# Kernel optimization log

Hardware: AMD Instinct MI355X
Metric: run time of the kernel (lower is better)

The kernel has to match this reference:

```python
"""Hybrid decoder trunk: DEPTH layers of parallel head groups (dilated sliding-window attention + HGRN2 gated linear recurrence), memory cross-attention and squared-ReLU MLP.

Inputs:  x (BATCH, SEQ, D_MODEL), mem (BATCH, N_MEM, D_MODEL), per-layer parameters stacked on a leading DEPTH axis.
Output:  (BATCH, SEQ, D_MODEL).
"""
import math
import jax, jax.numpy as jnp
from jax import lax
import numpy as np

D_MODEL = 1024
BATCH = 32
SEQ = 2048
DEPTH = 2

N_MEM = 256
EPS = 1e-6
NEG = -1e30
F_MIN = 1e-12
ATT_HEADS = 8
ATT_HEAD_DIM = 64
ATT_W = ATT_HEADS * ATT_HEAD_DIM
DILATED_PATTERNS = ((128, 1), (512, 4), (2048, 16))
BLK = 128
HG_HEADS = 4
HG_HEAD_DIM = 128
HG_W = HG_HEADS * HG_HEAD_DIM
HG_CHUNK = 32
MIX_W = ATT_W + HG_W
IN_W = 3 * ATT_W + 4 * HG_W
MEM_HEADS = 4
MEM_HEAD_DIM = D_MODEL // MEM_HEADS
D_FF = 4 * D_MODEL


def rms_norm(x, g):
    xf = x.astype(jnp.float32)
    y = xf * lax.rsqrt(jnp.mean(xf * xf, axis=-1, keepdims=True) + EPS)
    return (y * g.astype(jnp.float32)).astype(x.dtype)


def dilated_branch(q, k, v, window, dilation, slopes):
    """Causal dilated sliding window. q,k,v: (B,S,H,E) float32.
    Query t attends to t, t-d, t-2d, ... down to t-window. Keys are gathered by stride:
    positions with equal residue mod d form a subsequence on which the pattern is a
    banded window of window//d steps, swept in blocks of BLK queries (current + previous block of keys).
    Returns normalised output (B,S,H,E) and log-sum-exp (B,S,H)."""
    B_, S_, H_, E_ = q.shape
    steps = window // dilation
    L = S_ // dilation
    nb = -(-L // BLK)
    Lp = nb * BLK

    def split(t):
        t = t.reshape(B_, L, dilation, H_, E_).transpose(0, 2, 3, 1, 4)
        t = jnp.pad(t, ((0, 0), (0, 0), (0, 0), (0, Lp - L), (0, 0)))
        return t.reshape(B_, dilation, H_, nb, BLK, E_)

    def with_prev(t):
        prev = jnp.pad(t, ((0, 0), (0, 0), (0, 0), (1, 0), (0, 0), (0, 0)))[:, :, :, :-1]
        return jnp.concatenate([prev, t], axis=-2)

    qb = split(q)
    kx = with_prev(split(k))
    vx = with_prev(split(v))
    s = jnp.einsum('bdhnqe,bdhnke->bdhnqk', qb, kx) * (1.0 / math.sqrt(E_))
    qi = jnp.arange(BLK)[:, None]
    kj = jnp.arange(2 * BLK)[None, :]
    step = qi + BLK - kj
    blk = jnp.arange(nb)[:, None, None]
    valid = (step >= 0) & (step <= steps) & (blk * BLK + kj - BLK >= 0)
    bias = -slopes[:, None, None, None] * (step * dilation).astype(jnp.float32)[None, None]
    s = jnp.where(valid, s + bias, NEG)
    lse = jax.nn.logsumexp(s, axis=-1)
    p = jnp.where(valid, jnp.exp(s - lse[..., None]), 0.0)
    o = jnp.einsum('bdhnqk,bdhnke->bdhnqe', p, vx)
    o = o.reshape(B_, dilation, H_, Lp, E_)[:, :, :, :L].transpose(0, 3, 1, 2, 4).reshape(B_, S_, H_, E_)
    lse = lse.reshape(B_, dilation, H_, Lp)[..., :L].transpose(0, 3, 1, 2).reshape(B_, S_, H_)
    return o, lse


def hgrn2_recurrence(q, f_logit, i, lb):
    """HGRN2: f = lb + (1-lb) sigmoid(f_logit); S_t = diag(f_t) S_{t-1} + (1-f_t) i_t^T; o_t = S_t^T q_t.
    q, f_logit, i: (B,S,H,K); lb: (H,K). Chunkwise: exact intra-chunk pairwise decays, scan over chunks."""
    B_, S_, H_, K_ = q.shape
    q = jax.nn.silu(q.astype(jnp.float32))
    i = i.astype(jnp.float32)
    fl = f_logit.astype(jnp.float32)
    f = lb + (1.0 - lb) * jax.nn.sigmoid(fl)
    log_f = jnp.log(jnp.maximum(f, F_MIN))
    k = (1.0 - lb) * jax.nn.sigmoid(-fl)
    n = S_ // HG_CHUNK

    def chunks(t):
        return t.reshape(B_, n, HG_CHUNK, H_, K_).transpose(1, 0, 3, 2, 4)

    qc, kc, vc, gc = chunks(q), chunks(k), chunks(i), chunks(log_f)
    bc = jnp.cumsum(gc, axis=-2)
    causal = jnp.tril(jnp.ones((HG_CHUNK, HG_CHUNK), dtype=bool))[:, :, None]

    def step(state, inp):
        qt, kt, vt, bt = inp
        diff = bt[..., :, None, :] - bt[..., None, :, :]
        decay = jnp.where(causal, jnp.exp(jnp.where(causal, diff, 0.0)), 0.0)
        scores = jnp.einsum('bhtk,bhsk,bhtsk->bhts', qt, kt, decay)
        o = jnp.einsum('bhts,bhsv->bhtv', scores, vt) + jnp.einsum('bhtk,bhkv->bhtv', qt * jnp.exp(bt), state)
        b_last = bt[..., -1:, :]
        state = jnp.exp(b_last[..., 0, :])[..., None] * state + jnp.einsum('bhsk,bhsv->bhkv', kt * jnp.exp(b_last - bt), vt)
        return state, o

    state0 = jnp.zeros((B_, H_, K_, K_), jnp.float32)
    _, o = lax.scan(step, state0, (qc, kc, vc, bc))
    return o.transpose(1, 0, 3, 2, 4).reshape(B_, S_, H_, K_)


def setup_inputs(seed: int = 0) -> dict:
    key = jax.random.key(seed)
    ks = jax.random.split(key, 20)
    f32 = jnp.float32

    def w(k, shape, fan_in):
        return jax.random.normal(k, shape, f32) * fan_in ** -0.5

    def gain(k, shape):
        return 1.0 + 0.02 * jax.random.normal(k, shape, f32)

    return {
        "x": jax.random.normal(ks[0], (BATCH, SEQ, D_MODEL), f32),
        "mem": jax.random.normal(ks[1], (BATCH, N_MEM, D_MODEL), f32),
        "norm1_g": gain(ks[2], (DEPTH, D_MODEL)),
        "w_in": w(ks[3], (DEPTH, D_MODEL, IN_W), D_MODEL),
        "attn_qn_g": gain(ks[4], (DEPTH, ATT_HEAD_DIM)),
        "attn_kn_g": gain(ks[5], (DEPTH, ATT_HEAD_DIM)),
        "hg_lb": 0.1 * jax.random.normal(ks[6], (DEPTH, HG_W), f32),
        "hg_onorm_g": gain(ks[7], (DEPTH, HG_W)),
        "w_out": w(ks[8], (DEPTH, MIX_W, D_MODEL), MIX_W),
        "norm2_g": gain(ks[9], (DEPTH, D_MODEL)),
        "mem_norm_g": gain(ks[10], (DEPTH, D_MODEL)),
        "w_mq": w(ks[11], (DEPTH, D_MODEL, D_MODEL), D_MODEL),
        "w_mkv": w(ks[12], (DEPTH, D_MODEL, 2 * D_MODEL), D_MODEL),
        "mq_norm_g": gain(ks[13], (DEPTH, MEM_HEAD_DIM)),
        "mk_norm_g": gain(ks[14], (DEPTH, MEM_HEAD_DIM)),
        "w_mo": w(ks[15], (DEPTH, D_MODEL, D_MODEL), D_MODEL),
        "norm3_g": gain(ks[16], (DEPTH, D_MODEL)),
        "w_ff1": w(ks[17], (DEPTH, D_MODEL, D_FF), D_MODEL),
        "w_ff2": w(ks[18], (DEPTH, D_FF, D_MODEL), D_FF),
    }


def reference(x, mem, norm1_g, w_in, attn_qn_g, attn_kn_g, hg_lb, hg_onorm_g, w_out,
              norm2_g, mem_norm_g, w_mq, w_mkv, mq_norm_g, mk_norm_g, w_mo,
              norm3_g, w_ff1, w_ff2):
    B_, S_, _ = x.shape
    f32 = jnp.float32
    slopes = jnp.exp2(-8.0 / ATT_HEADS * jnp.arange(1, ATT_HEADS + 1, dtype=f32))
    p_lb = jax.nn.softmax(hg_lb.astype(f32), axis=0)
    lower_bounds = jnp.cumsum(p_lb, axis=0) - p_lb[0:1]
    cuts = np.cumsum([ATT_W, ATT_W, ATT_W, HG_W, HG_W, HG_W]).tolist()

    for l in range(DEPTH):
        h = rms_norm(x, norm1_g[l])
        z = h @ w_in[l]
        qa, ka, va, qh, fh, ih, gh = jnp.split(z, cuts, axis=-1)
        qa = rms_norm(qa.reshape(B_, S_, ATT_HEADS, ATT_HEAD_DIM), attn_qn_g[l]).astype(f32)
        ka = rms_norm(ka.reshape(B_, S_, ATT_HEADS, ATT_HEAD_DIM), attn_kn_g[l]).astype(f32)
        va = va.reshape(B_, S_, ATT_HEADS, ATT_HEAD_DIM).astype(f32)
        outs, lses = [], []
        for window, dilation in DILATED_PATTERNS:
            o_b, lse_b = dilated_branch(qa, ka, va, window, dilation, slopes)
            outs.append(o_b)
            lses.append(lse_b)
        wts = jax.nn.softmax(jnp.stack(lses, axis=0), axis=0)
        ya = jnp.sum(wts[..., None] * jnp.stack(outs, axis=0), axis=0).reshape(B_, S_, ATT_W)

        hs = (B_, S_, HG_HEADS, HG_HEAD_DIM)
        oh = hgrn2_recurrence(qh.reshape(hs), fh.reshape(hs), ih.reshape(hs),
                              lower_bounds[l].reshape(HG_HEADS, HG_HEAD_DIM))
        oh = rms_norm(oh, hg_onorm_g[l].reshape(HG_HEADS, HG_HEAD_DIM)).reshape(B_, S_, HG_W)
        yh = oh * jax.nn.silu(gh.astype(f32))

        y = jnp.concatenate([ya, yh], axis=-1).astype(x.dtype) @ w_out[l]
        x = x + y

        h = rms_norm(x, norm2_g[l])
        mn = rms_norm(mem, mem_norm_g[l])
        qm = rms_norm((h @ w_mq[l]).reshape(B_, S_, MEM_HEADS, MEM_HEAD_DIM), mq_norm_g[l]).astype(f32)
        km, vm = jnp.split(mn @ w_mkv[l], 2, axis=-1)
        km = rms_norm(km.reshape(B_, -1, MEM_HEADS, MEM_HEAD_DIM), mk_norm_g[l]).astype(f32)
        vm = vm.reshape(B_, -1, MEM_HEADS, MEM_HEAD_DIM).astype(f32)
        sm = jnp.einsum('bshe,bmhe->bhsm', qm, km) * (1.0 / math.sqrt(MEM_HEAD_DIM))
        pm = jax.nn.softmax(sm, axis=-1)
        om = jnp.einsum('bhsm,bmhe->bshe', pm, vm).reshape(B_, S_, D_MODEL)
        x = x + om.astype(x.dtype) @ w_mo[l]

        h = rms_norm(x, norm3_g[l])
        u = jnp.square(jax.nn.relu(h @ w_ff1[l]))
        x = x + u @ w_ff2[l]
    return x
```

## Files before the change

### kernel.hip

```cpp
#include <hip/hip_runtime.h>
#include <hip/hip_cooperative_groups.h>
#include <cstdio>
#include <cstdint>
namespace cg = cooperative_groups;
namespace pg8 {
#define PG8_LAS __attribute__((address_space(3)))
typedef unsigned short bf16_t;
typedef short bf16x8 __attribute__((ext_vector_type(8)));
typedef float f32x4 __attribute__((ext_vector_type(4)));
typedef unsigned u32x4 __attribute__((ext_vector_type(4)));
constexpr int BM = 256, BK = 64, HALF = 128, HTB = HALF * BK * 2  , STAGE_BYTES = 8 * HTB, NXCD = 8, WGM = 8;

__host__ __device__ __forceinline__ int lds_byte(int r, int c) { const int st = (r >> 4) * 2 + (c >> 5), rr = r & 15, cc = c & 31, ob = rr * 64 + cc * 2; return st * 1024 + (ob ^ (((ob >> 9) & 1) << 5)); }
__host__ __device__ __forceinline__ void stage_rc(int b, int& R, int& C) { const int st = b / 1024, sb = b % 1024, swz = sb ^ (((sb >> 9) & 1) << 5); R = (st >> 1) * 16 + swz / 64; C = (st & 1) * 32 + (swz % 64) / 2; }
__host__ __device__ __forceinline__ int perm32(int rho) { const int n = rho >> 4, i = rho & 15; return 8 * (i >> 2) + 4 * n + (i & 3); }

struct Unit { int pm, pn; };
struct Gemm { const bf16_t* A; const bf16_t* Bt; int M, N, K; };

struct StaticOrder {
    int nM, nN, nwg, G, c;
    __host__ __device__ void init(int M, int N, int G_, int c_) { nM = M / BM; nN = N / BM; nwg = nM * nN; G = G_; c = c_; }
    __host__ __device__ bool next(int i, Unit& u) const {
        const long L = (long)i * G + c; if (L >= nwg) return false;
        int wgid = (int)L; { const int q = nwg / NXCD, r = nwg % NXCD, xcd = wgid % NXCD, off = wgid / NXCD; wgid = (xcd < r ? xcd * (q + 1) : r * (q + 1) + (xcd - r) * q) + off; }
        const int nig = WGM * nN, gid = wgid / nig, fm = gid * WGM, gsz = (nM - fm) < WGM ? (nM - fm) : WGM;
        u.pm = fm + ((wgid % nig) % gsz); u.pn = (wgid % nig) / gsz; return true;
    }
    __device__ __forceinline__ void a_ready(const Unit&) const {}
    __device__ __forceinline__ void done(const Unit&) const {}
};

typedef float f32x2 __attribute__((ext_vector_type(2)));
typedef __bf16 bf16x2_t __attribute__((ext_vector_type(2)));
__device__ __forceinline__ unsigned cvt_pk_bf16(float lo, float hi) { f32x2 v = {lo, hi}; bf16x2_t b = __builtin_convertvector(v, bf16x2_t); return __builtin_bit_cast(unsigned, b); }
typedef unsigned u32x2 __attribute__((ext_vector_type(2)));
struct EpiDyn {
    static constexpr bool AFTER_DRAIN = false;
    int mode; bool perm;
    bf16_t* O; int ldc;
    const float* ssin; float* ssn; float* outf;
    __device__ __forceinline__ void operator()(const f32x4 (&acc)[2][2][4][2], const Unit& u, int wr, int wc, int fr, int fq) const {
        const int row0 = u.pm * BM + wr * 64 + fr; const int col0 = u.pn * BM + wc * 32 + 8 * fq;
        if (mode == 1) {
            const bool nx = ssn != nullptr, fin = outf != nullptr;
#pragma unroll
            for (int ai = 0; ai < 2; ++ai)
#pragma unroll
                for (int m = 0; m < 4; ++m) { const int row = row0 + ai * HALF + m * 16; bf16_t* rowp = O + (size_t)row * ldc + col0; float ssq = 0.f;
#pragma unroll
                    for (int bj = 0; bj < 2; ++bj) { const u32x4 bw = *(const u32x4*)(rowp + bj * HALF);
                        f32x4 v0 = acc[ai][bj][m][0], v1 = acc[ai][bj][m][1];
                        v0[0] += __builtin_bit_cast(float, bw.x << 16); v0[1] += __builtin_bit_cast(float, bw.x & 0xffff0000u); v0[2] += __builtin_bit_cast(float, bw.y << 16); v0[3] += __builtin_bit_cast(float, bw.y & 0xffff0000u);
                        v1[0] += __builtin_bit_cast(float, bw.z << 16); v1[1] += __builtin_bit_cast(float, bw.z & 0xffff0000u); v1[2] += __builtin_bit_cast(float, bw.w << 16); v1[3] += __builtin_bit_cast(float, bw.w & 0xffff0000u);
                        ssq += (v0[0] * v0[0] + v0[1] * v0[1]) + (v0[2] * v0[2] + v0[3] * v0[3]) + (v1[0] * v1[0] + v1[1] * v1[1]) + (v1[2] * v1[2] + v1[3] * v1[3]);
                        if (fin) { float* op = outf + (size_t)row * ldc + col0 + bj * HALF; *(f32x4*)op = v0; *(f32x4*)(op + 4) = v1; }
                        else { u32x4 w; w.x = cvt_pk_bf16(v0[0], v0[1]); w.y = cvt_pk_bf16(v0[2], v0[3]); w.z = cvt_pk_bf16(v1[0], v1[1]); w.w = cvt_pk_bf16(v1[2], v1[3]); *(u32x4*)(rowp + bj * HALF) = w; } }
                    if (nx) { ssq += __shfl_xor(ssq, 16); ssq += __shfl_xor(ssq, 32); if (fq == 0) (void)__hip_atomic_fetch_add(ssn + row, ssq, __ATOMIC_RELAXED, __HIP_MEMORY_SCOPE_AGENT); } }
        } else {
            const bool sq = (mode == 2), scl = ssin != nullptr;
#pragma unroll
            for (int ai = 0; ai < 2; ++ai)
#pragma unroll
                for (int m = 0; m < 4; ++m) { const int row = row0 + ai * HALF + m * 16; bf16_t* rowp = O + (size_t)row * ldc + col0;
                    const float sc = scl ? 1.0f / sqrtf(ssin[row] * (1.f / 1024.f) + 1e-6f) : 1.0f;
#pragma unroll
                    for (int bj = 0; bj < 2; ++bj) { f32x4 v0 = acc[ai][bj][m][0] * sc, v1 = acc[ai][bj][m][1] * sc;
                        if (sq) {
#pragma unroll
                            for (int e = 0; e < 4; ++e) { float a = v0[e] > 0.f ? v0[e] : 0.f; v0[e] = a * a; float b = v1[e] > 0.f ? v1[e] : 0.f; v1[e] = b * b; } }
                        u32x4 w; w.x = cvt_pk_bf16(v0[0], v0[1]); w.y = cvt_pk_bf16(v0[2], v0[3]); w.z = cvt_pk_bf16(v1[0], v1[1]); w.w = cvt_pk_bf16(v1[2], v1[3]);
                        *(u32x4*)(rowp + bj * HALF) = w; } }
        }
    }
};
template <class Epi, class Sched, bool ALIGN_EPI = false, bool SP2 = false>
__device__ __forceinline__ void gemm_phase(PG8_LAS unsigned char* lds, const Gemm g, const Sched& S, const Epi& E) {
    int tid_ = threadIdx.x; asm volatile("" : "+v"(tid_)); const int tid = tid_, wid = __builtin_amdgcn_readfirstlane(tid >> 6), lane = tid & 63, wr = wid >> 2, wc = wid & 3, fr = lane & 15, fq = lane >> 4;
    const int K = g.K, nt = K / BK;
    unsigned voffA[2], voffB[2];
#pragma unroll
    for (int i = 0; i < 2; ++i) { int R, C; stage_rc(tid * 16 + i * 8192, R, C); const int Rb = E.perm ? ((R & ~31) + perm32(R & 31)) : R;
        voffA[i] = (unsigned)(R * K + C) * 2u; voffB[i] = (unsigned)(Rb * K + C) * 2u; }
    const size_t kstep = (size_t)(BK * 2);
    const size_t hstep = (size_t)HALF * K * 2;
    const size_t tstep = 2 * hstep;
    const unsigned ldsw = (unsigned)wid * 1024u;
    const int aoff = lds_byte(wr * 64 + fr, fq * 8), boff = lds_byte(wc * 32 + fr, fq * 8);
#define PG8_SA(b, h) (((b) * 2 + (h)) * HTB)
#define PG8_SB(b, h) ((4 + (b) * 2 + (h)) * HTB)
#define PG8_STAGE(bufoff, gbase, voff) do { _Pragma("unroll") for (int _i = 0; _i < 2; ++_i) \
        __builtin_amdgcn_global_load_lds((const unsigned*)((const char*)(gbase) + (voff)[_i]), (PG8_LAS unsigned*)(lds + (bufoff) + ldsw + _i * 8192), 16, 0, 0); } while (0)
#define PG8_LDA(dst, b, h) do { _Pragma("unroll") for (int m = 0; m < 4; ++m) _Pragma("unroll") for (int k = 0; k < 2; ++k) dst[m][k] = *(const PG8_LAS bf16x8*)(lds + PG8_SA(b, h) + aoff + m * 2048 + k * 1024); } while (0)
#define PG8_LDB(dst, b, h) do { _Pragma("unroll") for (int n = 0; n < 2; ++n) _Pragma("unroll") for (int k = 0; k < 2; ++k) dst[n][k] = *(const PG8_LAS bf16x8*)(lds + PG8_SB(b, h) + boff + n * 2048 + k * 1024); } while (0)
#define PG8_MMA(ai, bj, At, Bt) do { __builtin_amdgcn_s_setprio(1); _Pragma("unroll") for (int m = 0; m < 4; ++m) _Pragma("unroll") for (int n = 0; n < 2; ++n) _Pragma("unroll") for (int k = 0; k < 2; ++k) \
        acc[ai][bj][m][n] = __builtin_amdgcn_mfma_f32_16x16x32_bf16(Bt[n][k], At[m][k], acc[ai][bj][m][n], 0, 0, 0); __builtin_amdgcn_s_setprio(0); } while (0)
#define PG8_WAIT_V(n) asm volatile("s_waitcnt vmcnt(" #n ")" ::: "memory")
#define PG8_WAIT_L(n) asm volatile("s_waitcnt lgkmcnt(" #n ")" ::: "memory")
#define PG8_BAR __builtin_amdgcn_s_barrier()
#define PG8_SCHED __builtin_amdgcn_sched_barrier(0)
    Unit cur, nxt; int ui = 0;
    if (!S.next(0, cur)) return;
    f32x4 acc[2][2][4][2];
#pragma unroll
    for (int a = 0; a < 2; ++a)
#pragma unroll
        for (int b = 0; b < 2; ++b)
#pragma unroll
            for (int m = 0; m < 4; ++m)
#pragma unroll
                for (int n = 0; n < 2; ++n) acc[a][b][m][n] = (f32x4){0.f, 0.f, 0.f, 0.f};
    bf16x8 At[4][2], B0[2][2], B1[2][2];
    const char* cA = (const char*)g.A + (size_t)cur.pm * tstep; const char* cB = (const char*)g.Bt + (size_t)cur.pn * tstep;
    S.a_ready(cur);
    if constexpr (SP2) {
        PG8_STAGE(PG8_SB(0, 0), cB, voffB); PG8_STAGE(PG8_SB(0, 1), cB + hstep, voffB); PG8_STAGE(PG8_SA(0, 0), cA, voffA); PG8_STAGE(PG8_SA(0, 1), cA + hstep, voffA);
        if (wr == 1) PG8_BAR;
        PG8_WAIT_V(2); PG8_BAR;
// ... 41 lines not shown
            PG8_BAR; PG8_WAIT_L(0); PG8_MMA(1, 0, At, B0); PG8_BAR; PG8_SCHED;
            PG8_STAGE(PG8_SB(1, 1), b3 + hstep, voffB);
            PG8_WAIT_V(6); PG8_BAR; PG8_MMA(1, 1, At, B1); PG8_BAR;
            }
        }
        if constexpr (ALIGN_EPI) { if (wr == 0) PG8_BAR; }
        if constexpr (!Epi::AFTER_DRAIN) { E(acc, cur, wr, wc, fr, fq); S.done(cur); }
        if (!has_next) break;
#pragma unroll
        for (int a = 0; a < 2; ++a)
#pragma unroll
            for (int b = 0; b < 2; ++b)
#pragma unroll
                for (int m = 0; m < 4; ++m)
#pragma unroll
                    for (int n = 0; n < 2; ++n) acc[a][b][m][n] = (f32x4){0.f, 0.f, 0.f, 0.f};
        cur = nxt; cA = nA; cB = nB; ++ui;
        if constexpr (ALIGN_EPI) { if (wr == 1) PG8_BAR; }
    }
    PG8_WAIT_V(0);
    if constexpr (!ALIGN_EPI) { if (wr == 0) PG8_BAR; }
    PG8_BAR;
    if constexpr (Epi::AFTER_DRAIN) { E.fused(acc, cur, wr, wc, fr, fq, lds, wid, lane); S.done(cur); }
#undef PG8_SA
#undef PG8_SB
#undef PG8_STAGE
#undef PG8_LDA
#undef PG8_LDB
#undef PG8_MMA
#undef PG8_WAIT_V
#undef PG8_WAIT_L
#undef PG8_BAR
#undef PG8_SCHED
}
}

#define LAS __attribute__((address_space(3)))
typedef unsigned short bf16_t;
typedef short bf16x8 __attribute__((ext_vector_type(8)));
typedef float f32x4 __attribute__((ext_vector_type(4)));
typedef unsigned u32x4 __attribute__((ext_vector_type(4)));
typedef unsigned u32x2 __attribute__((ext_vector_type(2)));

constexpr int T = 65536, DM = 1024, SEQ = 2048, NBATCH = 32, ZW = 3584, DFF = 4096, NMEMROWS = 8192;
constexpr float EPS = 1e-6f, LOG2E = 1.4426950408889634f, LN2 = 0.6931471805599453f;
constexpr size_t MiB = 1u << 20;
constexpr size_t WS_CTL = 0, CTL_BYTES = 2 * MiB;
constexpr size_t WS_SS = 256 * 1024;
constexpr int CW_BAR = 2048;
constexpr size_t WS_WB = 2 * MiB, WB_LAYER = 36 * MiB;
constexpr size_t WB_IN = 0, WB_OUT = 7 * MiB, WB_MQ = 9 * MiB, WB_MKV = 11 * MiB, WB_MO = 15 * MiB, WB_FF1 = 17 * MiB, WB_FF2 = 25 * MiB;
constexpr size_t WS_KM = 74 * MiB, KM_LAYER = 32 * MiB, VT_OFF = 16 * MiB;
constexpr size_t WS_YM = 138 * MiB, WS_ZU = 266 * MiB, WS_H = 778 * MiB;
constexpr size_t WS_MN = WS_YM, WS_KVT = WS_ZU + 448 * MiB;
constexpr size_t WS_QM = WS_ZU;
constexpr size_t WS_END = WS_H + 128 * MiB;
constexpr size_t OUT_OP = 0, OUT_LSE = 192 * MiB;
constexpr int LDS_BYTES = 147456;
constexpr int N_ATT_UNITS = NBATCH * 8 * 48;

#ifndef SKIP_HGRN
#define SKIP_HGRN 0
#endif
#ifndef SKIP_ATTN
#define SKIP_ATTN 0
#endif
#ifndef SKIP_XATTN
#define SKIP_XATTN 0
#endif
struct Params { const float* in[19]; float* out; unsigned char* ws; };

__device__ __forceinline__ unsigned f2bf(float f) { unsigned u = __builtin_bit_cast(unsigned, f); return (u + 0x7fffu + ((u >> 16) & 1u)) >> 16; }
__device__ __forceinline__ unsigned pk2(float lo, float hi) { return pg8::cvt_pk_bf16(lo, hi); }
__device__ __forceinline__ float bflo(unsigned w) { return __builtin_bit_cast(float, w << 16); }
__device__ __forceinline__ float bfhi(unsigned w) { return __builtin_bit_cast(float, w & 0xffff0000u); }
__device__ __forceinline__ void unpack8(const u32x4 w, float (&f)[8]) {
    f[0] = bflo(w.x); f[1] = bfhi(w.x); f[2] = bflo(w.y); f[3] = bfhi(w.y); f[4] = bflo(w.z); f[5] = bfhi(w.z); f[6] = bflo(w.w); f[7] = bfhi(w.w);
}
__device__ __forceinline__ u32x4 pack8(const float (&f)[8]) { u32x4 w; w.x = pk2(f[0], f[1]); w.y = pk2(f[2], f[3]); w.z = pk2(f[4], f[5]); w.w = pk2(f[6], f[7]); return w; }
__device__ __forceinline__ float wave_sum(float v) {
#pragma unroll
    for (int o = 1; o < 64; o <<= 1) v += __shfl_xor(v, o);
    return v;
}
#define DPPF(v, ctrl) __builtin_bit_cast(float, __builtin_amdgcn_mov_dpp(__builtin_bit_cast(int, (v)), (ctrl), 0xF, 0xF, true))
__device__ __forceinline__ float sum8_dpp(float v) { v += DPPF(v, 0xB1); v += DPPF(v, 0x4E); v += DPPF(v, 0x141); return v; }
__device__ __forceinline__ float sum16_dpp(float v) { v = sum8_dpp(v); v += DPPF(v, 0x128); return v; }
#define MFMA16(a, b, c) __builtin_amdgcn_mfma_f32_16x16x32_bf16((a), (b), (c), 0, 0, 0)
#define LDS_WAIT() asm volatile("s_waitcnt lgkmcnt(0)" ::: "memory")
#define LDS_BARRIER() do { asm volatile("s_waitcnt lgkmcnt(0)" ::: "memory"); __builtin_amdgcn_s_barrier(); asm volatile("" ::: "memory"); } while (0)

__device__ __forceinline__ void transpose_item(const float* W, int K, int N, bf16_t* WT, LAS float* scr, int item, int lane, const float* g = nullptr) {
    const int nblk = N / 32, kb = item / nblk, nb = item % nblk, k0 = 64 * kb, n0 = 32 * nb;
#pragma unroll 8
    for (int i = 0; i < 32; ++i) { const int kk = 2 * i + (lane >> 5); scr[kk * 33 + (lane & 31)] = W[(size_t)(k0 + kk) * N + n0 + (lane & 31)] * (g ? g[k0 + kk] : 1.0f); }
    LDS_WAIT();
    const int c = lane & 7;
#pragma unroll
    for (int j = 0; j < 4; ++j) { const int n = (lane >> 3) + 8 * j; const LAS float* s = scr + (8 * c) * 33 + n;
        u32x4 o; o.x = pk2(s[0 * 33], s[1 * 33]); o.y = pk2(s[2 * 33], s[3 * 33]); o.z = pk2(s[4 * 33], s[5 * 33]); o.w = pk2(s[6 * 33], s[7 * 33]);
        *(u32x4*)(WT + (size_t)(n0 + n) * K + k0 + 8 * c) = o; }
    LDS_WAIT();
}
__device__ __forceinline__ void rms_row_1024(const float* xrow, const float* g, bf16_t* orow, int lane) {
    const f32x4* xr = (const f32x4*)xrow + lane; const f32x4* gr = (const f32x4*)g + lane;
    f32x4 v[4]; float s = 0.f;
#pragma unroll
// ... 312 lines not shown
#pragma unroll
    for (int ks = 0; ks < 8; ++ks) { float f[8]; unpack8(qw[ks], f); const f32x4 g0 = *(const f32x4*)(gmq + 32 * ks + fq * 8), g1 = *(const f32x4*)(gmq + 32 * ks + fq * 8 + 4);
        f[0] *= sc * g0.x; f[1] *= sc * g0.y; f[2] *= sc * g0.z; f[3] *= sc * g0.w; f[4] *= sc * g1.x; f[5] *= sc * g1.y; f[6] *= sc * g1.z; f[7] *= sc * g1.w;
        Q[ks] = __builtin_bit_cast(bf16x8, pack8(f)); }
}
template <bool FIRST>
__device__ __forceinline__ void xattn_sp_stage(bf16x8 (&P0)[4], bf16x8 (&P1)[4], float& sum0, float& sum1, float& m0, float& m1, const LAS bf16_t* SB, const bf16x8 (&Q0)[8], const bf16x8 (&Q1)[8], int fr, int fq) {
#pragma unroll
    for (int kc = 0; kc < 4; ++kc) {
        f32x4 a00 = (f32x4){0.f, 0.f, 0.f, 0.f}, a01 = a00, a10 = a00, a11 = a00;
#pragma unroll
        for (int ks = 0; ks < 8; ++ks) {
            const bf16x8 ka = *(const LAS bf16x8*)(SB + (32 * kc + fr) * 264 + 32 * ks + fq * 8), kb = *(const LAS bf16x8*)(SB + (32 * kc + 16 + fr) * 264 + 32 * ks + fq * 8);
            a00 = MFMA16(ka, Q0[ks], a00); a10 = MFMA16(ka, Q1[ks], a10); a01 = MFMA16(kb, Q0[ks], a01); a11 = MFMA16(kb, Q1[ks], a11);
        }
        if (FIRST && kc == 0) {
            float x0 = fmaxf(fmaxf(a00[0], a00[1]), fmaxf(a00[2], a00[3])), x1 = fmaxf(fmaxf(a10[0], a10[1]), fmaxf(a10[2], a10[3]));
            x0 = fmaxf(x0, __shfl_xor(x0, 16)); x0 = fmaxf(x0, __shfl_xor(x0, 32)); x1 = fmaxf(x1, __shfl_xor(x1, 16)); x1 = fmaxf(x1, __shfl_xor(x1, 32));
            m0 = x0; m1 = x1;
        }
        float pe[8], pf[8];
#pragma unroll
        for (int j = 0; j < 4; ++j) { pe[j] = __builtin_amdgcn_exp2f(a00[j] - m0); pe[4 + j] = __builtin_amdgcn_exp2f(a01[j] - m0); pf[j] = __builtin_amdgcn_exp2f(a10[j] - m1); pf[4 + j] = __builtin_amdgcn_exp2f(a11[j] - m1); }
#pragma unroll
        for (int e = 0; e < 8; ++e) { sum0 += pe[e]; sum1 += pf[e]; }
        P0[kc] = __builtin_bit_cast(bf16x8, pack8(pe)); P1[kc] = __builtin_bit_cast(bf16x8, pack8(pf));
        asm volatile("" ::: "memory");
    }
}
__device__ __forceinline__ void xattn_pv_stage(const LAS bf16_t* SB, const bf16x8 (&P0a)[4], const bf16x8 (&P0b)[4], const bf16x8 (&P1a)[4], const bf16x8 (&P1b)[4], float inv0, float inv1, bf16_t* o0, bf16_t* o1, int fr, int fq) {
    f32x4 O0[8], O1[8];
#pragma unroll
    for (int dt = 0; dt < 8; ++dt) { O0[dt] = (f32x4){0.f, 0.f, 0.f, 0.f}; O1[dt] = (f32x4){0.f, 0.f, 0.f, 0.f}; }
#pragma unroll
    for (int kc = 0; kc < 8; ++kc) {
        const bf16x8 p0 = kc < 4 ? P0a[kc & 3] : P0b[kc & 3], p1 = kc < 4 ? P1a[kc & 3] : P1b[kc & 3];
#pragma unroll
        for (int dt = 0; dt < 8; ++dt) {
            const LAS bf16_t* vp = SB + (16 * dt + fr) * 264 + 32 * kc + 4 * fq;
            const u32x2 lo = *(const LAS u32x2*)vp, hi = *(const LAS u32x2*)(vp + 16);
            const u32x4 w = (u32x4){lo.x, lo.y, hi.x, hi.y};
            const bf16x8 va = __builtin_bit_cast(bf16x8, w);
            O0[dt] = MFMA16(va, p0, O0[dt]); O1[dt] = MFMA16(va, p1, O1[dt]);
            if (dt == 7) asm volatile("" ::: "memory");
        }
    }
#pragma unroll
    for (int dt = 0; dt < 8; ++dt) {
        u32x2 w; w.x = pk2(O0[dt][0] * inv0, O0[dt][1] * inv0); w.y = pk2(O0[dt][2] * inv0, O0[dt][3] * inv0); *(u32x2*)(o0 + 16 * dt) = w;
        u32x2 v; v.x = pk2(O1[dt][0] * inv1, O1[dt][1] * inv1); v.y = pk2(O1[dt][2] * inv1, O1[dt][3] * inv1); *(u32x2*)(o1 + 16 * dt) = v;
    }
}
__device__ __forceinline__ void xattn_phase(LAS unsigned char* lds, const bf16_t* QM, const bf16_t* KM, const bf16_t* VT, bf16_t* OM, const float* gmq, int bid, int G, int tid0) {
    LAS bf16_t* SB0 = (LAS bf16_t*)lds; LAS bf16_t* SB1 = (LAS bf16_t*)(lds + 67584);
    if (bid >= 1024) return;
    u32x4 pre[8];
    { const int u0 = bid; int t0 = tid0; asm volatile("" : "+v"(t0)); xattn_ld(pre, KM + (size_t)((u0 >> 5) * 4 + ((u0 >> 3) & 3)) * 65536, t0); }
    for (int u = bid; u < 1024; u += G) {
        int tid_ = threadIdx.x; asm volatile("" : "+v"(tid_));
        const int tid = tid_, lane = tid & 63, fr = lane & 15, fq = lane >> 4, wave = __builtin_amdgcn_readfirstlane(tid >> 6);
        const int b = u >> 5, h = (u >> 3) & 3, qb = u & 7;
        const bf16_t* KMp = KM + (size_t)(b * 4 + h) * 65536; const bf16_t* VTp = VT + (size_t)(b * 4 + h) * 65536;
        const size_t trow = (size_t)b * SEQ + qb * 256 + 32 * wave + fr;
        xattn_st(SB0, pre, tid);
        bf16x8 Q0[8], Q1[8];
        xattn_q_frags(Q0, QM + trow * 1024 + h * 256 + fq * 8, gmq, fq);
        asm volatile("" ::: "memory");
        xattn_q_frags(Q1, QM + (trow + 16) * 1024 + h * 256 + fq * 8, gmq, fq);
        bf16x8 P0a[4], P0b[4], P1a[4], P1b[4];
        float m0, m1, sum0, sum1;
        LDS_BARRIER();
        m0 = 0.f; m1 = 0.f; sum0 = 0.f; sum1 = 0.f;
        xattn_sp_stage<true>(P0a, P1a, sum0, sum1, m0, m1, SB0, Q0, Q1, fr, fq);
        { u32x4 t1[8]; xattn_ld(t1, KMp + 128 * 256, tid); xattn_st(SB1, t1, tid); } LDS_BARRIER();
        xattn_sp_stage<false>(P0b, P1b, sum0, sum1, m0, m1, SB1, Q0, Q1, fr, fq);
        sum0 += __shfl_xor(sum0, 16); sum0 += __shfl_xor(sum0, 32); sum1 += __shfl_xor(sum1, 16); sum1 += __shfl_xor(sum1, 32);
        const float inv0 = __builtin_amdgcn_rcpf(sum0), inv1 = __builtin_amdgcn_rcpf(sum1);
        bf16_t* o0 = OM + trow * 1024 + h * 256 + 4 * fq; bf16_t* o1 = o0 + 16 * 1024;
        { u32x4 t2[8]; xattn_ld(t2, VTp, tid); xattn_st(SB0, t2, tid); } xattn_ld(pre, VTp + 128 * 256, tid); LDS_BARRIER();
        xattn_pv_stage(SB0, P0a, P0b, P1a, P1b, inv0, inv1, o0, o1, fr, fq);
        xattn_st(SB1, pre, tid);
        { const int un = u + G; if (un < 1024) xattn_ld(pre, KM + (size_t)((un >> 5) * 4 + ((un >> 3) & 3)) * 65536, tid); }
        LDS_BARRIER();
        xattn_pv_stage(SB1, P0a, P0b, P1a, P1b, inv0, inv1, o0 + 128, o1 + 128, fr, fq);
    }
}

#define XB_TMO      128
#define XB_XCNT(j)  (256  + 64 * (j))
#define XB_XSUB(j)  (1280 + 64 * (j))
#define XB_XGEN(j)  (2304 + 64 * (j))
#define XB_TOP      3328
#define XB_TOPGEN   3392
#define XCD_BAR_WORDS 3456
#define XB_SPIN_CAP (1u << 18)

__device__ __forceinline__ unsigned xb_ld(unsigned* p)              { return __hip_atomic_load(p, __ATOMIC_RELAXED, __HIP_MEMORY_SCOPE_AGENT); }
__device__ __forceinline__ unsigned xb_add(unsigned* p, unsigned v) { return __hip_atomic_fetch_add(p, v, __ATOMIC_RELAXED, __HIP_MEMORY_SCOPE_AGENT); }
__device__ __forceinline__ unsigned xb_xcc_id() { return (unsigned)__builtin_amdgcn_s_getreg((3 << 11) | 20) & 0xFu; }
#define XB_SPIN(cond, bar) do { unsigned _sp = 0; while (cond) { __builtin_amdgcn_s_sleep(1); \
    if ((++_sp & 255u) == 0u) { if (xb_ld(&(bar)[XB_TMO])) break; if (_sp > XB_SPIN_CAP) { atomicAdd(&(bar)[XB_TMO], 1u); break; } } } } while (0)

struct XcdBarrier {
    unsigned* bar; unsigned x;
    volatile LAS unsigned* st;
};

__device__ __forceinline__ XcdBarrier xcd_barrier_post(unsigned* bar, volatile LAS unsigned* st) {
    XcdBarrier b; b.bar = bar; b.x = xb_xcc_id(); b.st = st;
    if (threadIdx.x == 0) (void)xb_add(&bar[XB_XCNT(b.x)], 1u);
    return b;
}
__device__ __forceinline__ void xcd_barrier_complete(unsigned* bar, unsigned x, unsigned& nloc, unsigned& nx) {
    const unsigned G = gridDim.x * gridDim.y * gridDim.z;
    unsigned sum, cnt, mine, sp = 0u;
    for (;;) {
        sum = 0u; cnt = 0u; mine = 0u;
#pragma unroll
        for (unsigned j = 0; j < 16; ++j) { const unsigned c = xb_ld(&bar[XB_XCNT(j)]); sum += c; cnt += (c > 0u) ? 1u : 0u; mine = (j == x) ? c : mine; }
        if (sum == G) break;
        __builtin_amdgcn_s_sleep(1);
        if ((++sp & 255u) == 0u) { if (xb_ld(&bar[XB_TMO])) break; if (sp > XB_SPIN_CAP) { atomicAdd(&bar[XB_TMO], 1u); break; } }
    }
    nloc = mine > 0u ? mine : 1u; nx = cnt > 0u ? cnt : 1u;
}

__device__ __forceinline__ void xcd_barrier(const XcdBarrier& b) {
    asm volatile("s_waitcnt vmcnt(0)" ::: "memory");
    __syncthreads();
    if (threadIdx.x == 0) {
        unsigned* bar = b.bar;
        __builtin_amdgcn_s_waitcnt(0);
        unsigned nloc = b.st[0], nx = b.st[1];
        if (nloc == 0u) { xcd_barrier_complete(bar, b.x, nloc, nx); b.st[0] = nloc; b.st[1] = nx; }
        const unsigned old = xb_add(&bar[XB_XSUB(b.x)], 1u);
        const unsigned gen = old / nloc;
        if (old + 1u == (gen + 1u) * nloc) {
            __builtin_amdgcn_fence(__ATOMIC_RELEASE, "agent");
            asm volatile("s_waitcnt vmcnt(0)" ::: "memory");
            const unsigned og = xb_add(&bar[XB_TOP], 1u);
            const unsigned tg = og / nx;
            if (og + 1u == (tg + 1u) * nx) xb_add(&bar[XB_TOPGEN], 1u);
            else XB_SPIN(xb_ld(&bar[XB_TOPGEN]) == tg, bar);
            __builtin_amdgcn_fence(__ATOMIC_ACQUIRE, "agent");
            xb_add(&bar[XB_XGEN(b.x)], 1u);
            asm volatile("s_waitcnt vmcnt(0)" ::: "memory");
        } else {
            XB_SPIN(xb_ld(&bar[XB_XGEN(b.x)]) == gen, bar);
            __builtin_amdgcn_fence(__ATOMIC_ACQUIRE, "agent");
            asm volatile("s_waitcnt vmcnt(0)" ::: "memory");
        }
    }
    __syncthreads();
}

constexpr int N_PHASES = 5 + 16;
__global__ void __launch_bounds__(512, 2) mega_fwd(Params P) {
    extern __shared__ __attribute__((aligned(16))) unsigned char smem[];
    LAS unsigned char* lds = (LAS unsigned char*)smem;
    cg::grid_group grid = cg::this_grid();
    if (threadIdx.x < 8) ((LAS unsigned*)(lds + LDS_BYTES - 32))[threadIdx.x] = 0u;
    __syncthreads();
    const XcdBarrier xbar = xcd_barrier_post((unsigned*)(P.ws + WS_CTL) + CW_BAR, (volatile LAS unsigned*)(lds + LDS_BYTES - 32));
    grid.sync();
    for (int ph = 0; ph < N_PHASES; ++ph) {
        int tid_ = threadIdx.x, bid_ = blockIdx.x; asm volatile("" : "+v"(tid_)); asm volatile("" : "+s"(bid_));
        const int tid = tid_, bid = bid_, lane = tid & 63, wave = __builtin_amdgcn_readfirstlane(tid >> 6);
        const int G = gridDim.x, gw = bid * 8 + wave, NGW = G * 8;
        const int gtid = bid * 512 + tid, NGT = G * 512;
        unsigned char* ws = P.ws;
        bf16_t* Xb = (bf16_t*)(ws + WS_H); bf16_t* ZU = (bf16_t*)(ws + WS_ZU); bf16_t* YM = (bf16_t*)(ws + WS_YM); bf16_t* QM = (bf16_t*)(ws + WS_QM);
        bf16_t* OP = (bf16_t*)((unsigned char*)P.out + OUT_OP); float* LSE = (float*)((unsigned char*)P.out + OUT_LSE);
        bf16_t* MN = (bf16_t*)(ws + WS_MN); bf16_t* KVT = (bf16_t*)(ws + WS_KVT);
        const float* x_in = P.in[0]; float* X = P.out;
        int lyr = 0, kind = -1;
        float* SS = (float*)(ws + WS_SS);
        if (ph == 0) {
            LAS float* scr = (LAS float*)(lds + wave * 16384);
            constexpr int NI_IN = 16 * 112, NI_SQ = 16 * 32, NI_MKV = 16 * 64, NI_FF1 = 16 * 128, NI_FF2 = 64 * 32;
            constexpr int NI_LAYER = NI_IN + 3 * NI_SQ + NI_MKV + NI_FF1 + NI_FF2;
            for (int it = gw; it < 2 * NI_LAYER; it += NGW) {
                const int l = it / NI_LAYER; int r = it % NI_LAYER;
                unsigned char* wb = ws + WS_WB + (size_t)l * WB_LAYER;
                if (r < NI_IN) { transpose_item(P.in[3] + (size_t)l * 1024 * 3584, 1024, 3584, (bf16_t*)(wb + WB_IN), scr, r, lane, P.in[2] + l * 1024); continue; } r -= NI_IN;
                if (r < NI_SQ) { transpose_item(P.in[8] + (size_t)l * 1024 * 1024, 1024, 1024, (bf16_t*)(wb + WB_OUT), scr, r, lane); continue; } r -= NI_SQ;
                if (r < NI_SQ) { transpose_item(P.in[11] + (size_t)l * 1024 * 1024, 1024, 1024, (bf16_t*)(wb + WB_MQ), scr, r, lane, P.in[9] + l * 1024); continue; } r -= NI_SQ;
                if (r < NI_MKV) { transpose_item(P.in[12] + (size_t)l * 1024 * 2048, 1024, 2048, (bf16_t*)(wb + WB_MKV), scr, r, lane); continue; } r -= NI_MKV;
                if (r < NI_SQ) { transpose_item(P.in[15] + (size_t)l * 1024 * 1024, 1024, 1024, (bf16_t*)(wb + WB_MO), scr, r, lane); continue; } r -= NI_SQ;
                if (r < NI_FF1) { transpose_item(P.in[17] + (size_t)l * 1024 * 4096, 1024, 4096, (bf16_t*)(wb + WB_FF1), scr, r, lane, P.in[16] + l * 1024); continue; } r -= NI_FF1;
                transpose_item(P.in[18] + (size_t)l * 4096 * 1024, 4096, 1024, (bf16_t*)(wb + WB_FF2), scr, r, lane);
            }
            for (int it = gw; it < 2 * NMEMROWS; it += NGW) { const int l = it / NMEMROWS, row = it % NMEMROWS; rms_row_1024(P.in[1] + (size_t)row * 1024, P.in[10] + l * 1024, MN + ((size_t)l * NMEMROWS + row) * 1024, lane); }
            for (int row = gw; row < T; row += NGW) prep_row_1024(x_in + (size_t)row * 1024, Xb + (size_t)row * 1024, SS + row, lane);
        } else if (ph <= 2) {
        } else if (ph == 3) {
            lyr = 0; kind = 0;
        } else if (ph == 4) {
            lyr = 0; kind = 1;
            for (int it = gw; it < 2 * NMEMROWS * 4; it += NGW) {
                const int l = it / (NMEMROWS * 4), rem = it % (NMEMROWS * 4), row = rem >> 2, h = rem & 3;
                const bf16_t* src = KVT + ((size_t)l * NMEMROWS + row) * 2048 + h * 256 + lane * 4;
                const u32x2 w = *(const u32x2*)src;
                float f0 = bflo(w.x), f1 = bfhi(w.x), f2 = bflo(w.y), f3 = bfhi(w.y);
                const float rstd = 1.0f / sqrtf(wave_sum(f0 * f0 + f1 * f1 + f2 * f2 + f3 * f3) * (1.f / 256.f) + EPS);
                const f32x4 gv = *(const f32x4*)(P.in[14] + l * 256 + lane * 4);
                u32x2 o; o.x = pk2(f0 * rstd * gv.x, f1 * rstd * gv.y); o.y = pk2(f2 * rstd * gv.z, f3 * rstd * gv.w);
                bf16_t* dst = (bf16_t*)(ws + WS_KM + (size_t)l * KM_LAYER) + ((size_t)((row >> 8) * 4 + h) * 256 + (row & 255)) * 256 + lane * 4;
                *(u32x2*)dst = o;
            }
            for (int it = gtid; it < 2 * 32 * 4 * 32 * 256; it += NGT) {
                const int dd = it & 255, mg = (it >> 8) & 31, h = (it >> 13) & 3, b = (it >> 15) & 31, l = it >> 20;
                const bf16_t* src = KVT + ((size_t)l * NMEMROWS + b * 256 + mg * 8) * 2048 + 1024 + h * 256 + dd;
                u32x4 o;
                o.x = (unsigned)src[0 * 2048] | ((unsigned)src[1 * 2048] << 16); o.y = (unsigned)src[2 * 2048] | ((unsigned)src[3 * 2048] << 16);
                o.z = (unsigned)src[4 * 2048] | ((unsigned)src[5 * 2048] << 16); o.w = (unsigned)src[6 * 2048] | ((unsigned)src[7 * 2048] << 16);
                bf16_t* dst = (bf16_t*)(ws + WS_KM + (size_t)l * KM_LAYER + VT_OFF) + ((size_t)(b * 4 + h) * 256 + dd) * 256 + mg * 8;
                *(u32x4*)dst = o;
            }
        } else {
            const int idx = ph - 5;
            if (idx < 7) { lyr = 0; kind = idx + 2; } else { lyr = 1; kind = idx - 7; }
        }
        if (kind == 1 || kind == 2 || kind == 5) {
            const int l = lyr, k = kind;
            if (k == 0) {
            } else if (k == 1) {
#if SKIP_HGRN
                for (int it = gtid; it < T * 64; it += NGT) { const int t = it >> 6, c8 = it & 63; *(u32x4*)(YM + (size_t)t * 1024 + 512 + c8 * 8) = (u32x4){0u, 0u, 0u, 0u}; }
#else
                for (int u = bid; u < 128; u += G) hgrn_unit(lds, ZU, YM, P.in[6], P.in[7] + l * 512, l, u, tid);
#endif
                int tid2 = tid; asm volatile("" : "+v"(tid2));
                if (!SKIP_ATTN) attn_loop(lds, ZU, OP, LSE, P.in[4] + l * 64, P.in[5] + l * 64, (unsigned*)(ws + WS_CTL) + 64 * (1 + l), tid2);
            } else if (k == 2) {
                for (int it = gtid; it < T * 64; it += NGT) {
                    const int t = it >> 6, c8 = it & 63, h = c8 >> 3;
                    if (SKIP_ATTN) { *(u32x4*)(YM + (size_t)t * 1024 + c8 * 8) = (u32x4){0u, 0u, 0u, 0u}; continue; }
                    const float l0 = LSE[((size_t)0 * T + t) * 8 + h], l1 = LSE[((size_t)1 * T + t) * 8 + h], l2 = LSE[((size_t)2 * T + t) * 8 + h];
                    const float mx = fmaxf(l0, fmaxf(l1, l2));
                    float w0 = __expf(l0 - mx), w1 = __expf(l1 - mx), w2 = __expf(l2 - mx);
                    const float inv = 1.0f / (w0 + w1 + w2); w0 *= inv; w1 *= inv; w2 *= inv;
                    float a[8], bq[8], cq[8];
                    unpack8(*(const u32x4*)(OP + ((size_t)0 * T + t) * 512 + c8 * 8), a);
                    unpack8(*(const u32x4*)(OP + ((size_t)1 * T + t) * 512 + c8 * 8), bq);
                    unpack8(*(const u32x4*)(OP + ((size_t)2 * T + t) * 512 + c8 * 8), cq);
#pragma unroll
                    for (int e = 0; e < 8; ++e) a[e] = w0 * a[e] + w1 * bq[e] + w2 * cq[e];
                    *(u32x4*)(YM + (size_t)t * 1024 + c8 * 8) = pack8(a);
                }
            } else if (k == 5) {
                const bf16_t* KM = (const bf16_t*)(ws + WS_KM + (size_t)l * KM_LAYER); const bf16_t* VT = (const bf16_t*)(ws + WS_KM + (size_t)l * KM_LAYER + VT_OFF);
#if SKIP_XATTN
                for (int it = gtid; it < T * 128; it += NGT) *(u32x4*)(YM + (size_t)it * 8) = (u32x4){0u, 0u, 0u, 0u};
#else
                xattn_phase(lds, QM, KM, VT, YM, P.in[13] + l * 256, bid, G, tid);
                __syncthreads();
#endif
            }
        }
        if (ph == 1 || ph == 2 || (kind >= 0 && kind != 1 && kind != 2 && kind != 5)) {
            const int l = lyr, k = kind;
            const unsigned char* wb = ws + WS_WB + (size_t)l * WB_LAYER;
            float* ssl = SS + (size_t)(3 * l) * T;
            pg8::Gemm gj{nullptr, nullptr, 0, 0, 0};
            pg8::EpiDyn E{0, true, nullptr, 0, nullptr, nullptr, nullptr};
            if (kind < 0) {
                const int lm = ph - 1;
                gj = pg8::Gemm{MN + (size_t)lm * NMEMROWS * 1024, (const bf16_t*)(ws + WS_WB + (size_t)lm * WB_LAYER + WB_MKV), NMEMROWS, 2048, 1024};
                E = pg8::EpiDyn{0, true, KVT + (size_t)lm * NMEMROWS * 2048, 2048, nullptr, nullptr, nullptr};
            } else if (k == 0) {
                gj = pg8::Gemm{Xb, (const bf16_t*)(wb + WB_IN), T, ZW, 1024}; E = pg8::EpiDyn{0, true, ZU, ZW, ssl, nullptr, nullptr};
            } else if (k == 3) {
                gj = pg8::Gemm{YM, (const bf16_t*)(wb + WB_OUT), T, 1024, 1024}; E = pg8::EpiDyn{1, true, Xb, 1024, nullptr, ssl + T, nullptr};
            } else if (k == 4) {
                gj = pg8::Gemm{Xb, (const bf16_t*)(wb + WB_MQ), T, 1024, 1024}; E = pg8::EpiDyn{0, true, QM, 1024, ssl + T, nullptr, nullptr};
            } else if (k == 6) {
                gj = pg8::Gemm{YM, (const bf16_t*)(wb + WB_MO), T, 1024, 1024}; E = pg8::EpiDyn{1, true, Xb, 1024, nullptr, ssl + 2 * T, nullptr};
            } else if (k == 7) {
                gj = pg8::Gemm{Xb, (const bf16_t*)(wb + WB_FF1), T, DFF, 1024}; E = pg8::EpiDyn{2, true, ZU, DFF, ssl + 2 * T, nullptr, nullptr};
            } else {
                gj = pg8::Gemm{ZU, (const bf16_t*)(wb + WB_FF2), T, 1024, DFF};
                E = pg8::EpiDyn{1, true, Xb, 1024, nullptr, l == 0 ? SS + (size_t)3 * T : nullptr, l == 1 ? X : nullptr};
            }
            pg8::StaticOrder S; S.init(gj.M, gj.N, G, bid);
            pg8::gemm_phase<pg8::EpiDyn, pg8::StaticOrder, true, true>(lds, gj, S, E);
        }
        if (ph + 1 < N_PHASES && ph != 1 && ph != 2) {
            asm volatile("s_waitcnt vmcnt(0) lgkmcnt(0)" ::: "memory");
            __syncthreads();
            xcd_barrier(xbar);
        }
    }
}

extern "C" void kernel_launch(void* const* d_in, const int* in_sizes, int n_in, void* d_out, int out_size, void* d_ws, size_t ws_size, hipStream_t stream) {
    static int grid = 0;
    if (grid == 0) {
        if (n_in != 19 || in_sizes[0] != T * DM || out_size != T * DM || ws_size < WS_END) {
            fprintf(stderr, "kernel_launch: unexpected shapes: n_in %d in0 %d out %d ws %zu (need %zu)\n", n_in, n_in > 0 ? in_sizes[0] : -1, out_size, ws_size, (size_t)WS_END);
            grid = -1; return;
        }
        int dev = 0, cus = 0, per_cu = 0;
        hipGetDevice(&dev);
        hipDeviceGetAttribute(&cus, hipDeviceAttributeMultiprocessorCount, dev);
        hipFuncSetAttribute((const void*)mega_fwd, hipFuncAttributeMaxDynamicSharedMemorySize, LDS_BYTES);
        hipOccupancyMaxActiveBlocksPerMultiprocessor(&per_cu, (const void*)mega_fwd, 512, LDS_BYTES);
        if (per_cu < 1) { fprintf(stderr, "kernel_launch: occupancy query returned %d\n", per_cu); per_cu = 1; }
        grid = cus * per_cu;
        (void)hipGetLastError();
    }
    if (grid < 0) return;
    hipMemsetAsync((char*)d_ws + WS_CTL, 0, CTL_BYTES, stream);
    Params p{};
    for (int i = 0; i < 19; ++i) p.in[i] = (const float*)d_in[i];
    p.out = (float*)d_out; p.ws = (unsigned char*)d_ws;
    void* args[] = {&p};
    hipError_t e = hipLaunchCooperativeKernel((const void*)mega_fwd, dim3(grid), dim3(512), args, LDS_BYTES, stream);
    if (e != hipSuccess) fprintf(stderr, "cooperative launch failed: %s (grid %d)\n", hipGetErrorString(e), grid);
}
```

Baseline: 5.725 ms.

## Restructure phase schedule, precompute RMS scales in LDS, separate KV-transpose phase

Reorganises the megakernel phase table so the memory KV GEMMs for both layers run as their own phases, followed by a dedicated KV-transpose phase, and adds a grid barrier after every phase. It relocates the MN and KVT workspace buffers into the ZU region. GEMM epilogues that apply an RMS-norm scale now read it from a per-workgroup LDS table computed once up front, instead of a global load and rsqrt per row. The xattn setup hoists the wave index out of the loop. The extra barriers add sync cost, and the LDS table assumes a fixed tile ordering per workgroup.

```diff
diff --git a/kernel.hip b/kernel.hip
--- a/kernel.hip
+++ b/kernel.hip
@@ -40,6 +40,7 @@
     int mode; bool perm;
     bf16_t* O; int ldc;
     const float* ssin; float* ssn; float* outf;
+    const PG8_LAS float* rs; int pm0;
     __device__ __forceinline__ void operator()(const f32x4 (&acc)[2][2][4][2], const Unit& u, int wr, int wc, int fr, int fq) const {
         const int row0 = u.pm * BM + wr * 64 + fr; const int col0 = u.pn * BM + wc * 32 + 8 * fq;
         if (mode == 1) {
@@ -63,7 +64,7 @@
             for (int ai = 0; ai < 2; ++ai)
 #pragma unroll
                 for (int m = 0; m < 4; ++m) { const int row = row0 + ai * HALF + m * 16; bf16_t* rowp = O + (size_t)row * ldc + col0;
-                    const float sc = scl ? 1.0f / sqrtf(ssin[row] * (1.f / 1024.f) + 1e-6f) : 1.0f;
+                    const float sc = rs ? rs[((u.pm - pm0) >> 3) * 256 + (row & 255)] : (scl ? 1.0f / sqrtf(ssin[row] * (1.f / 1024.f) + 1e-6f) : 1.0f);
 #pragma unroll
                     for (int bj = 0; bj < 2; ++bj) { f32x4 v0 = acc[ai][bj][m][0] * sc, v1 = acc[ai][bj][m][1] * sc;
                         if (sq) {
@@ -211,7 +212,7 @@
 constexpr size_t WB_IN = 0, WB_OUT = 7 * MiB, WB_MQ = 9 * MiB, WB_MKV = 11 * MiB, WB_MO = 15 * MiB, WB_FF1 = 17 * MiB, WB_FF2 = 25 * MiB;
 constexpr size_t WS_KM = 74 * MiB, KM_LAYER = 32 * MiB, VT_OFF = 16 * MiB;
 constexpr size_t WS_YM = 138 * MiB, WS_ZU = 266 * MiB, WS_H = 778 * MiB;
-constexpr size_t WS_MN = WS_YM, WS_KVT = WS_ZU + 448 * MiB;
+constexpr size_t WS_MN = WS_ZU, WS_KVT = WS_ZU + 32 * MiB;
 constexpr size_t WS_QM = WS_ZU;
 constexpr size_t WS_END = WS_H + 128 * MiB;
 constexpr size_t OUT_OP = 0, OUT_LSE = 192 * MiB;
@@ -630,13 +631,14 @@
     }
 }
 __device__ __forceinline__ void xattn_phase(LAS unsigned char* lds, const bf16_t* QM, const bf16_t* KM, const bf16_t* VT, bf16_t* OM, const float* gmq, int bid, int G, int tid0) {
+    const int wave = __builtin_amdgcn_readfirstlane(tid0 >> 6);
     LAS bf16_t* SB0 = (LAS bf16_t*)lds; LAS bf16_t* SB1 = (LAS bf16_t*)(lds + 67584);
     if (bid >= 1024) return;
     u32x4 pre[8];
-    { const int u0 = bid; int t0 = tid0; asm volatile("" : "+v"(t0)); xattn_ld(pre, KM + (size_t)((u0 >> 5) * 4 + ((u0 >> 3) & 3)) * 65536, t0); }
+    { const int u0 = bid; xattn_ld(pre, KM + (size_t)((u0 >> 5) * 4 + ((u0 >> 3) & 3)) * 65536, tid0); }
     for (int u = bid; u < 1024; u += G) {
-        int tid_ = threadIdx.x; asm volatile("" : "+v"(tid_));
-        const int tid = tid_, lane = tid & 63, fr = lane & 15, fq = lane >> 4, wave = __builtin_amdgcn_readfirstlane(tid >> 6);
+        int tid_ = tid0; asm volatile("" : "+v"(tid_));
+        const int tid = tid_, lane = tid & 63, fr = lane & 15, fq = lane >> 4;
         const int b = u >> 5, h = (u >> 3) & 3, qb = u & 7;
         const bf16_t* KMp = KM + (size_t)(b * 4 + h) * 65536; const bf16_t* VTp = VT + (size_t)(b * 4 + h) * 65536;
         const size_t trow = (size_t)b * SEQ + qb * 256 + 32 * wave + fr;
@@ -732,7 +734,7 @@
     __syncthreads();
 }
 
-constexpr int N_PHASES = 5 + 16;
+constexpr int N_PHASES = 4 + 18;
 __global__ void __launch_bounds__(512, 2) mega_fwd(Params P) {
     extern __shared__ __attribute__((aligned(16))) unsigned char smem[];
     LAS unsigned char* lds = (LAS unsigned char*)smem;
@@ -751,7 +753,9 @@
         bf16_t* OP = (bf16_t*)((unsigned char*)P.out + OUT_OP); float* LSE = (float*)((unsigned char*)P.out + OUT_LSE);
         bf16_t* MN = (bf16_t*)(ws + WS_MN); bf16_t* KVT = (bf16_t*)(ws + WS_KVT);
         const float* x_in = P.in[0]; float* X = P.out;
-        int lyr = 0, kind = -1;
+        bool is_gemm = false;
+        pg8::Gemm gj{nullptr, nullptr, 0, 0, 0};
+        pg8::EpiDyn E{0, true, nullptr, 0, nullptr, nullptr, nullptr};
         float* SS = (float*)(ws + WS_SS);
         if (ph == 0) {
             LAS float* scr = (LAS float*)(lds + wave * 16384);
@@ -771,10 +775,11 @@
             for (int it = gw; it < 2 * NMEMROWS; it += NGW) { const int l = it / NMEMROWS, row = it % NMEMROWS; rms_row_1024(P.in[1] + (size_t)row * 1024, P.in[10] + l * 1024, MN + ((size_t)l * NMEMROWS + row) * 1024, lane); }
             for (int row = gw; row < T; row += NGW) prep_row_1024(x_in + (size_t)row * 1024, Xb + (size_t)row * 1024, SS + row, lane);
         } else if (ph <= 2) {
+            const int l = ph - 1;
+            gj = pg8::Gemm{MN + (size_t)l * NMEMROWS * 1024, (const bf16_t*)(ws + WS_WB + (size_t)l * WB_LAYER + WB_MKV), NMEMROWS, 2048, 1024};
+            E = pg8::EpiDyn{0, true, KVT + (size_t)l * NMEMROWS * 2048, 2048, nullptr, nullptr, nullptr, nullptr, 0};
+            is_gemm = true;
         } else if (ph == 3) {
-            lyr = 0; kind = 0;
-        } else if (ph == 4) {
-            lyr = 0; kind = 1;
             for (int it = gw; it < 2 * NMEMROWS * 4; it += NGW) {
                 const int l = it / (NMEMROWS * 4), rem = it % (NMEMROWS * 4), row = rem >> 2, h = rem & 3;
                 const bf16_t* src = KVT + ((size_t)l * NMEMROWS + row) * 2048 + h * 256 + lane * 4;
@@ -796,12 +801,12 @@
                 *(u32x4*)dst = o;
             }
         } else {
-            const int idx = ph - 5;
-            if (idx < 7) { lyr = 0; kind = idx + 2; } else { lyr = 1; kind = idx - 7; }
-        }
-        if (kind == 1 || kind == 2 || kind == 5) {
-            const int l = lyr, k = kind;
+            const int l = (ph - 4) / 9, k = (ph - 4) % 9;
+            const unsigned char* wb = ws + WS_WB + (size_t)l * WB_LAYER;
+            const float* xcur = (l == 0) ? x_in : X;
+            float* ssl = SS + (size_t)(3 * l) * T;
             if (k == 0) {
+                gj = pg8::Gemm{Xb, (const bf16_t*)(wb + WB_IN), T, ZW, 1024}; E = pg8::EpiDyn{0, true, ZU, ZW, ssl, nullptr, nullptr, nullptr, 0}; is_gemm = true;
             } else if (k == 1) {
 #if SKIP_HGRN
                 for (int it = gtid; it < T * 64; it += NGT) { const int t = it >> 6, c8 = it & 63; *(u32x4*)(YM + (size_t)t * 1024 + 512 + c8 * 8) = (u32x4){0u, 0u, 0u, 0u}; }
@@ -826,6 +831,10 @@
                     for (int e = 0; e < 8; ++e) a[e] = w0 * a[e] + w1 * bq[e] + w2 * cq[e];
                     *(u32x4*)(YM + (size_t)t * 1024 + c8 * 8) = pack8(a);
                 }
+            } else if (k == 3) {
+                gj = pg8::Gemm{YM, (const bf16_t*)(wb + WB_OUT), T, 1024, 1024}; E = pg8::EpiDyn{1, true, Xb, 1024, nullptr, ssl + T, nullptr, nullptr, 0}; is_gemm = true;
+            } else if (k == 4) {
+                gj = pg8::Gemm{Xb, (const bf16_t*)(wb + WB_MQ), T, 1024, 1024}; E = pg8::EpiDyn{0, true, QM, 1024, ssl + T, nullptr, nullptr, nullptr, 0}; is_gemm = true;
             } else if (k == 5) {
                 const bf16_t* KM = (const bf16_t*)(ws + WS_KM + (size_t)l * KM_LAYER); const bf16_t* VT = (const bf16_t*)(ws + WS_KM + (size_t)l * KM_LAYER + VT_OFF);
 #if SKIP_XATTN
@@ -834,36 +843,29 @@
                 xattn_phase(lds, QM, KM, VT, YM, P.in[13] + l * 256, bid, G, tid);
                 __syncthreads();
 #endif
-            }
-        }
-        if (ph == 1 || ph == 2 || (kind >= 0 && kind != 1 && kind != 2 && kind != 5)) {
-            const int l = lyr, k = kind;
-            const unsigned char* wb = ws + WS_WB + (size_t)l * WB_LAYER;
-            float* ssl = SS + (size_t)(3 * l) * T;
-            pg8::Gemm gj{nullptr, nullptr, 0, 0, 0};
-            pg8::EpiDyn E{0, true, nullptr, 0, nullptr, nullptr, nullptr};
-            if (kind < 0) {
-                const int lm = ph - 1;
-                gj = pg8::Gemm{MN + (size_t)lm * NMEMROWS * 1024, (const bf16_t*)(ws + WS_WB + (size_t)lm * WB_LAYER + WB_MKV), NMEMROWS, 2048, 1024};
-                E = pg8::EpiDyn{0, true, KVT + (size_t)lm * NMEMROWS * 2048, 2048, nullptr, nullptr, nullptr};
-            } else if (k == 0) {
-                gj = pg8::Gemm{Xb, (const bf16_t*)(wb + WB_IN), T, ZW, 1024}; E = pg8::EpiDyn{0, true, ZU, ZW, ssl, nullptr, nullptr};
-            } else if (k == 3) {
-                gj = pg8::Gemm{YM, (const bf16_t*)(wb + WB_OUT), T, 1024, 1024}; E = pg8::EpiDyn{1, true, Xb, 1024, nullptr, ssl + T, nullptr};
-            } else if (k == 4) {
-                gj = pg8::Gemm{Xb, (const bf16_t*)(wb + WB_MQ), T, 1024, 1024}; E = pg8::EpiDyn{0, true, QM, 1024, ssl + T, nullptr, nullptr};
             } else if (k == 6) {
-                gj = pg8::Gemm{YM, (const bf16_t*)(wb + WB_MO), T, 1024, 1024}; E = pg8::EpiDyn{1, true, Xb, 1024, nullptr, ssl + 2 * T, nullptr};
+                gj = pg8::Gemm{YM, (const bf16_t*)(wb + WB_MO), T, 1024, 1024}; E = pg8::EpiDyn{1, true, Xb, 1024, nullptr, ssl + 2 * T, nullptr, nullptr, 0}; is_gemm = true;
             } else if (k == 7) {
-                gj = pg8::Gemm{Xb, (const bf16_t*)(wb + WB_FF1), T, DFF, 1024}; E = pg8::EpiDyn{2, true, ZU, DFF, ssl + 2 * T, nullptr, nullptr};
+                gj = pg8::Gemm{Xb, (const bf16_t*)(wb + WB_FF1), T, DFF, 1024}; E = pg8::EpiDyn{2, true, ZU, DFF, ssl + 2 * T, nullptr, nullptr, nullptr, 0}; is_gemm = true;
             } else {
                 gj = pg8::Gemm{ZU, (const bf16_t*)(wb + WB_FF2), T, 1024, DFF};
-                E = pg8::EpiDyn{1, true, Xb, 1024, nullptr, l == 0 ? SS + (size_t)3 * T : nullptr, l == 1 ? X : nullptr};
+                E = pg8::EpiDyn{1, true, Xb, 1024, nullptr, l == 0 ? SS + (size_t)3 * T : nullptr, l == 1 ? X : nullptr, nullptr, 0}; is_gemm = true;
             }
+        }
+        if (is_gemm) {
             pg8::StaticOrder S; S.init(gj.M, gj.N, G, bid);
+            if (E.ssin != nullptr) {
+                pg8::Unit u0;
+                if (S.next(0, u0)) {
+                    LAS float* RS = (LAS float*)(lds + 131072);
+                    for (int i = tid; i < 2048; i += 512) { const int pmx = u0.pm + 8 * (i >> 8); if (pmx < S.nM) RS[i] = 1.0f / sqrtf(E.ssin[pmx * 256 + (i & 255)] * (1.f / 1024.f) + EPS); }
+                    E.rs = RS; E.pm0 = u0.pm;
+                }
+                __syncthreads();
+            }
             pg8::gemm_phase<pg8::EpiDyn, pg8::StaticOrder, true, true>(lds, gj, S, E);
         }
-        if (ph + 1 < N_PHASES && ph != 1 && ph != 2) {
+        if (ph + 1 < N_PHASES) {
             asm volatile("s_waitcnt vmcnt(0) lgkmcnt(0)" ::: "memory");
             __syncthreads();
             xcd_barrier(xbar);
```

Result: no change. 5.669 ms (-1.0%).
